# Kernel optimization log

Measured on AMD Instinct MI355X. Metric: run time of the kernel, lower is better.

The kernel has to match this reference:

```python
import jax, jax.numpy as jnp
from jax import lax

D_MODEL = 2048
BATCH = 2
SEQ = 4096
DEPTH = 4

GRID_W = 64
RET_HEADS = 8
RET_DK = 128
RET_DV = 128
RET_CHUNK = 128
ROPE_THETA = 10000.0
NA_HEADS = 8
NA_DH = 128
NA_WIN_ROWS = 8
NA_WIN_COLS = 16
SC_WIDTH = 1024
SC_WIDTH_K = 3
CF_WIDTH = 1024
CF_WIDTH_K = 31
D_FF = 4 * D_MODEL
N_BRANCH = 4
EPS = 1e-6

IN_SPLITS = (RET_HEADS * RET_DK, RET_HEADS * RET_DK, RET_HEADS * RET_DV, RET_HEADS * RET_DV,
             NA_HEADS * NA_DH, NA_HEADS * NA_DH, NA_HEADS * NA_DH,
             SC_WIDTH, SC_WIDTH, SC_WIDTH,
             2 * CF_WIDTH,
             N_BRANCH * D_MODEL)
D_IN = (2 * RET_HEADS * RET_DK + 2 * RET_HEADS * RET_DV + 3 * NA_HEADS * NA_DH
        + 3 * SC_WIDTH + 2 * CF_WIDTH + N_BRANCH * D_MODEL)


def rms_norm(x, g):
    xf = x.astype(jnp.float32)
    y = xf * lax.rsqrt(jnp.mean(xf * xf, axis=-1, keepdims=True) + EPS)
    return (y * g.astype(jnp.float32)).astype(x.dtype)


def layer_norm(x, g, b):
    xf = x.astype(jnp.float32)
    mu = jnp.mean(xf, axis=-1, keepdims=True)
    var = jnp.mean(jnp.square(xf - mu), axis=-1, keepdims=True)
    y = (xf - mu) * lax.rsqrt(var + EPS)
    return (y * g.astype(jnp.float32) + b.astype(jnp.float32)).astype(x.dtype)


def split_cols(z, sizes):
    outs, start = [], 0
    for s in sizes:
        outs.append(z[..., start:start + s])
        start += s
    return outs


def rope(x, pos):
    half = x.shape[-1] // 2
    inv = ROPE_THETA ** (-jnp.arange(half, dtype=jnp.float32) / half)
    ang = pos.astype(jnp.float32)[:, None] * inv[None, :]
    cos = jnp.cos(ang)[None, :, None, :]
    sin = jnp.sin(ang)[None, :, None, :]
    x1 = x[..., :half].astype(jnp.float32)
    x2 = x[..., half:].astype(jnp.float32)
    return jnp.concatenate([x1 * cos - x2 * sin, x1 * sin + x2 * cos], axis=-1)


def depthwise_conv(x, w):
    k = w.shape[0]
    return lax.conv_general_dilated(
        x, w[:, None, :].astype(x.dtype), (1,), [(k // 2, k // 2)],
        dimension_numbers=('NWC', 'WIO', 'NWC'), feature_group_count=x.shape[-1])


def retention_scan(q, k, v, log_gamma, include_diag):
    b, t, h, dk = q.shape
    dv = v.shape[-1]
    c = RET_CHUNK
    n = t // c
    qc = q.reshape(b, n, c, h, dk).transpose(1, 0, 3, 2, 4)
    kc = k.reshape(b, n, c, h, dk).transpose(1, 0, 3, 2, 4)
    vc = v.reshape(b, n, c, h, dv).transpose(1, 0, 3, 2, 4)
    j = jnp.arange(c, dtype=jnp.float32)
    diff = j[:, None] - j[None, :]
    mask = (diff >= 0) if include_diag else (diff > 0)
    inner_decay = jnp.where(mask[None], jnp.exp(log_gamma[:, None, None] * jnp.where(mask, diff, 0.0)[None]), 0.0)
    q_decay = jnp.exp(log_gamma[:, None] * (j[None, :] + 1.0))
    k_decay = jnp.exp(log_gamma[:, None] * (c - 1.0 - j[None, :]))
    chunk_decay = jnp.exp(log_gamma * c)

    def step(state, xs):
        qi, ki, vi = xs
        s = jnp.einsum('bhqd,bhkd->bhqk', qi, ki) * inner_decay
        inner = jnp.einsum('bhqk,bhkv->bhqv', s, vi)
        cross = jnp.einsum('bhqd,bhdv->bhqv', qi * q_decay[..., None], state)
        state = chunk_decay[:, None, None] * state + jnp.einsum('bhkd,bhkv->bhdv', ki * k_decay[..., None], vi)
        return state, inner + cross

    state0 = jnp.zeros((b, h, dk, dv), jnp.float32)
    _, out = lax.scan(step, state0, (qc, kc, vc))
    return out.transpose(1, 0, 3, 2, 4).reshape(b, t, h, dv)


def retention_branch(rq, rk, rv, rg, decay_logit_f, decay_logit_b, pos):
    b, t, _ = rq.shape
    q = rope(rq.reshape(b, t, RET_HEADS, RET_DK), pos)
    k = rope(rk.reshape(b, t, RET_HEADS, RET_DK), pos) * (RET_DK ** -0.5)
    v = rv.reshape(b, t, RET_HEADS, RET_DV).astype(jnp.float32)
    lg_f = jax.nn.log_sigmoid(decay_logit_f.astype(jnp.float32))
    lg_b = jax.nn.log_sigmoid(decay_logit_b.astype(jnp.float32))
    y_f = retention_scan(q, k, v, lg_f, True)
    y_b = jnp.flip(retention_scan(jnp.flip(q, 1), jnp.flip(k, 1), jnp.flip(v, 1), lg_b, False), 1)
    y = y_f + y_b
    mu = jnp.mean(y, axis=-1, keepdims=True)
    var = jnp.mean(jnp.square(y - mu), axis=-1, keepdims=True)
    y = ((y - mu) * lax.rsqrt(var + EPS)).reshape(b, t, RET_HEADS * RET_DV)
    return jax.nn.silu(rg) * y.astype(rg.dtype)


def neighborhood_attention(nq, nk, nv, rpb):
    b, t, _ = nq.shape
    rows = t // GRID_W
    kr = min(NA_WIN_ROWS, rows)
    kc = NA_WIN_COLS
    qg = nq.reshape(b, rows, GRID_W, NA_HEADS, NA_DH)
    kg = nk.reshape(b, rows, GRID_W, NA_HEADS, NA_DH)
    vg = nv.reshape(b, rows, GRID_W, NA_HEADS, NA_DH)
    cols = jnp.arange(GRID_W)
    col_start = jnp.clip(cols - kc // 2, 0, GRID_W - kc)
    col_idx = col_start[:, None] + jnp.arange(kc)[None, :]
    dc = col_idx - cols[:, None] + (NA_WIN_COLS - 1)
    rpb32 = rpb.astype(jnp.float32)
    scale = NA_DH ** -0.5

    def one_row(r):
        row_start = jnp.clip(r - kr // 2, 0, rows - kr)
        q_r = lax.dynamic_index_in_dim(qg, r, axis=1, keepdims=False)
        k_rows = lax.dynamic_slice_in_dim(kg, row_start, kr, axis=1)
        v_rows = lax.dynamic_slice_in_dim(vg, row_start, kr, axis=1)
        k_win = k_rows[:, :, col_idx]
        v_win = v_rows[:, :, col_idx]
        dr = row_start + jnp.arange(kr) - r + (NA_WIN_ROWS - 1)
        bias = rpb32[:, dr[:, None, None], dc[None, :, :]]
        s = jnp.einsum('bqhd,brqkhd->bhqrk', q_r, k_win).astype(jnp.float32) * scale
        s = s + bias.transpose(0, 2, 1, 3)[None]
        p = jax.nn.softmax(s.reshape(b, NA_HEADS, GRID_W, kr * kc), axis=-1)
        p = p.reshape(b, NA_HEADS, GRID_W, kr, kc).astype(v_win.dtype)
        return jnp.einsum('bhqrk,brqkhd->bqhd', p, v_win)

    out = lax.map(one_row, jnp.arange(rows))
    return out.transpose(1, 0, 2, 3, 4).reshape(b, t, NA_HEADS * NA_DH)


def hybrid_mixer(h, w_in, dec_f, dec_b, rpb, sc_w, cf_w, cf_g, cf_b, w_ret_o, w_na_o, w_sc_o, w_cf_o, w_o, pos):
    b, t, _ = h.shape
    z = jnp.einsum('btd,de->bte', h, w_in)
    rq, rk, rv, rg, nq, nk, nv, s_b, s_c, s_x, c_glu, g_br = split_cols(z, IN_SPLITS)
    y_ret = retention_branch(rq, rk, rv, rg, dec_f, dec_b, pos)
    y_na = neighborhood_attention(nq, nk, nv, rpb)
    y_sc = s_b * depthwise_conv(s_c * s_x, sc_w)
    a, g = jnp.split(c_glu, 2, axis=-1)
    y_cf = jax.nn.silu(layer_norm(depthwise_conv(a * jax.nn.sigmoid(g), cf_w), cf_g, cf_b))
    gates = jax.nn.sigmoid(g_br.reshape(b, t, N_BRANCH, D_MODEL))
    merged = (gates[:, :, 0] * jnp.einsum('btk,kd->btd', y_ret, w_ret_o)
              + gates[:, :, 1] * jnp.einsum('btk,kd->btd', y_na, w_na_o)
              + gates[:, :, 2] * jnp.einsum('btk,kd->btd', y_sc, w_sc_o)
              + gates[:, :, 3] * jnp.einsum('btk,kd->btd', y_cf, w_cf_o))
    return jnp.einsum('btd,de->bte', merged, w_o)


def setup_inputs(seed: int = 0) -> dict:
    key = jax.random.key(seed)
    ks = jax.random.split(key, 24)
    f32 = jnp.float32
    nrm = lambda k, shape, s: jax.random.normal(k, shape, f32) * s
    base_logit = jnp.log(2.0 ** (5.0 + jnp.arange(RET_HEADS, dtype=f32)) - 1.0)
    return {
        "x": nrm(ks[0], (BATCH, SEQ, D_MODEL), 1.0),
        "c": nrm(ks[1], (BATCH, D_MODEL), 1.0),
        "w_ada": nrm(ks[2], (DEPTH, D_MODEL, 6 * D_MODEL), D_MODEL ** -0.5),
        "b_ada": nrm(ks[3], (DEPTH, 6 * D_MODEL), 0.02),
        "g_pre_mix": 1.0 + nrm(ks[4], (DEPTH, D_MODEL), 0.05),
        "g_post_mix": 1.0 + nrm(ks[5], (DEPTH, D_MODEL), 0.05),
        "g_pre_mlp": 1.0 + nrm(ks[6], (DEPTH, D_MODEL), 0.05),
        "g_post_mlp": 1.0 + nrm(ks[7], (DEPTH, D_MODEL), 0.05),
        "w_in": nrm(ks[8], (DEPTH, D_MODEL, D_IN), D_MODEL ** -0.5),
        "ret_decay_fwd": base_logit[None] + nrm(ks[9], (DEPTH, RET_HEADS), 0.1),
        "ret_decay_bwd": base_logit[None] + nrm(ks[10], (DEPTH, RET_HEADS), 0.1),
        "na_rpb": nrm(ks[11], (DEPTH, NA_HEADS, 2 * NA_WIN_ROWS - 1, 2 * NA_WIN_COLS - 1), 0.1),
        "sc_conv": nrm(ks[12], (DEPTH, SC_WIDTH_K, SC_WIDTH), SC_WIDTH_K ** -0.5),
        "cf_conv": nrm(ks[13], (DEPTH, CF_WIDTH_K, CF_WIDTH), CF_WIDTH_K ** -0.5),
        "cf_ln_g": 1.0 + nrm(ks[14], (DEPTH, CF_WIDTH), 0.05),
        "cf_ln_b": nrm(ks[15], (DEPTH, CF_WIDTH), 0.02),
        "w_ret_o": nrm(ks[16], (DEPTH, RET_HEADS * RET_DV, D_MODEL), (RET_HEADS * RET_DV) ** -0.5),
        "w_na_o": nrm(ks[17], (DEPTH, NA_HEADS * NA_DH, D_MODEL), (NA_HEADS * NA_DH) ** -0.5),
        "w_sc_o": nrm(ks[18], (DEPTH, SC_WIDTH, D_MODEL), SC_WIDTH ** -0.5),
        "w_cf_o": nrm(ks[19], (DEPTH, CF_WIDTH, D_MODEL), CF_WIDTH ** -0.5),
        "w_o": nrm(ks[20], (DEPTH, D_MODEL, D_MODEL), D_MODEL ** -0.5),
        "w_ff1": nrm(ks[21], (DEPTH, D_MODEL, D_FF), D_MODEL ** -0.5),
        "w_ff2": nrm(ks[22], (DEPTH, D_FF, D_MODEL), D_FF ** -0.5),
    }


def reference(x, c, w_ada, b_ada, g_pre_mix, g_post_mix, g_pre_mlp, g_post_mlp, w_in,
              ret_decay_fwd, ret_decay_bwd, na_rpb, sc_conv, cf_conv, cf_ln_g, cf_ln_b,
              w_ret_o, w_na_o, w_sc_o, w_cf_o, w_o, w_ff1, w_ff2):
    t = x.shape[1]
    pos = jnp.arange(t, dtype=jnp.int32)
    c_act = jax.nn.silu(c)
    for l in range(DEPTH):
        mod = jnp.einsum('bd,de->be', c_act, w_ada[l]) + b_ada[l]
        sh1, sc1, ga1, sh2, sc2, ga2 = jnp.split(mod[:, None, :], 6, axis=-1)
        h = rms_norm(x, g_pre_mix[l]) * (1 + sc1) + sh1
        y = hybrid_mixer(h, w_in[l], ret_decay_fwd[l], ret_decay_bwd[l], na_rpb[l], sc_conv[l], cf_conv[l],
                         cf_ln_g[l], cf_ln_b[l], w_ret_o[l], w_na_o[l], w_sc_o[l], w_cf_o[l], w_o[l], pos)
        x = x + ga1 * rms_norm(y, g_post_mix[l])
        h = rms_norm(x, g_pre_mlp[l]) * (1 + sc2) + sh2
        u = jnp.square(jax.nn.relu(jnp.einsum('btd,df->btf', h, w_ff1[l])))
        y = jnp.einsum('btf,fd->btd', u, w_ff2[l])
        x = x + ga2 * rms_norm(y, g_post_mlp[l])
    return x
```

## Files before the change

kernel.hip:

```cpp
#include <hip/hip_runtime.h>
#include <cstdio>
#include <cstdint>

#define LAS __attribute__((address_space(3)))
#define GAS __attribute__((address_space(1)))
#ifndef MK_SINGLE_LAUNCH
#define MK_SINGLE_LAUNCH 1
#endif

typedef unsigned short bf16;
typedef short bf16x8 __attribute__((ext_vector_type(8)));
typedef float f32x4 __attribute__((ext_vector_type(4)));
typedef float f32x2 __attribute__((ext_vector_type(2)));
typedef unsigned u32x4 __attribute__((ext_vector_type(4)));
typedef unsigned u32x2 __attribute__((ext_vector_type(2)));

__device__ __forceinline__ unsigned pk_bf16(float lo, float hi) { unsigned r; asm("v_cvt_pk_bf16_f32 %0, %1, %2" : "=v"(r) : "v"(lo), "v"(hi)); return r; }
__device__ __forceinline__ float bf_lo(unsigned w) { return __uint_as_float(w << 16); }
__device__ __forceinline__ float bf_hi(unsigned w) { return __uint_as_float(w & 0xffff0000u); }
__device__ __forceinline__ float fsigmoid(float x) { return __builtin_amdgcn_rcpf(1.0f + __expf(-x)); }
__device__ __forceinline__ float wave_sum(float v) {
#pragma unroll
    for (int o = 1; o < 64; o <<= 1) v += __shfl_xor(v, o);
    return v;
}
#define MFMA16(a, b, c) __builtin_amdgcn_mfma_f32_16x16x32_bf16((a), (b), (c), 0, 0, 0)
#define LDS_WAIT() asm volatile("s_waitcnt lgkmcnt(0)" ::: "memory")
#define VM_WAIT() asm volatile("s_waitcnt vmcnt(0)" ::: "memory")

namespace pg8 {
#define PG8_LAS __attribute__((address_space(3)))
typedef unsigned short bf16_t;
constexpr int BM = 256, BK = 64, HALF = 128, HTB = HALF * BK * 2, STAGE_BYTES = 8 * HTB, NXCD = 8, WGM = 8;

__host__ __device__ __forceinline__ int lds_byte(int r, int c) { const int st = (r >> 4) * 2 + (c >> 5), rr = r & 15, cc = c & 31, ob = rr * 64 + cc * 2; return st * 1024 + (ob ^ (((ob >> 9) & 1) << 5)); }
__host__ __device__ __forceinline__ void stage_rc(int b, int& R, int& C) { const int st = b / 1024, sb = b % 1024, swz = sb ^ (((sb >> 9) & 1) << 5); R = (st >> 1) * 16 + swz / 64; C = (st & 1) * 32 + (swz % 64) / 2; }
__host__ __device__ __forceinline__ int perm32(int rho) { const int n = rho >> 4, i = rho & 15; return 8 * (i >> 2) + 4 * n + (i & 3); }

struct Unit { int pm, pn; };
struct Gemm { const bf16_t* A; const bf16_t* Bt; int M, N, K; };

struct StaticOrder {
    int nM, nN, nwg, G, c;
    __host__ __device__ void init(int M, int N, int G_, int c_) { nM = M / BM; nN = N / BM; nwg = nM * nN; G = G_; c = c_; }
    __host__ __device__ bool next(int i, Unit& u) const {
        const long L = (long)i * G + c; if (L >= nwg) return false;
        int wgid = (int)L; { const int q = nwg / NXCD, r = nwg % NXCD, xcd = wgid % NXCD, off = wgid / NXCD; wgid = (xcd < r ? xcd * (q + 1) : r * (q + 1) + (xcd - r) * q) + off; }
        const int nig = WGM * nN, gid = wgid / nig, fm = gid * WGM, gsz = (nM - fm) < WGM ? (nM - fm) : WGM;
        u.pm = fm + ((wgid % nig) % gsz); u.pn = (wgid % nig) / gsz; return true;
    }
    __device__ __forceinline__ void a_ready(const Unit&) const {}
    __device__ __forceinline__ void done(const Unit&) const {}
};

struct EpiF32 {
    static constexpr bool PERM = false, AFTER_DRAIN = false, KHOOK = false;
    float* C; int ldc;
    __device__ __forceinline__ void operator()(const f32x4 (&acc)[2][2][4][2], const Unit& u, int wr, int wc, int fr, int fq) const {
// ... 314 lines not shown
            const int l = it / I_L; int r = it - l * I_L;
            if (r < I_IN) { transpose_item(a.in[8] + (size_t)l * D * DIN, DIN, (bf16*)(ws + WS_WIN) + (size_t)l * DIN * D, D, 0, scr, r / 640, r % 640, lane); continue; } r -= I_IN;
            if (r < 4 * I_BR) { const int br = r / I_BR, rr = r % I_BR;
                transpose_item(a.in[16 + br] + (size_t)l * 1024 * D, D, (bf16*)(ws + WS_WCAT) + (size_t)l * D * YCW, YCW, 1024 * br, scr, rr / 64, rr % 64, lane); continue; } r -= 4 * I_BR;
            if (r < I_O) { transpose_item(a.in[20] + (size_t)l * D * D, D, (bf16*)(ws + WS_WO) + (size_t)l * D * D, D, 0, scr, r / 64, r % 64, lane); continue; } r -= I_O;
            if (r < I_1) { transpose_item(a.in[21] + (size_t)l * D * DFF, DFF, (bf16*)(ws + WS_W1) + (size_t)l * DFF * D, D, 0, scr, r / 256, r % 256, lane); continue; } r -= I_1;
            transpose_item(a.in[22] + (size_t)l * DFF * D, D, (bf16*)(ws + WS_W2) + (size_t)l * D * DFF, DFF, 0, scr, r / 64, r % 64, lane);
        }
    }
    __syncthreads();
    {
        LAS float* cact = (LAS float*)lds;
        LAS float* red = (LAS float*)(lds + 16384);
        const float* c = a.in[1];
        for (int i = tid; i < 2 * D; i += 512) { const float v = c[i]; cact[i] = v * fsigmoid(v) ; }
        __syncthreads();
        for (int it = bid; it < DEPTH * 48; it += G) {
            const int l = it / 48, cb = it % 48;
            const float* W = a.in[2] + (size_t)l * D * MODW + cb * 256 + 4 * lane;
            f32x4 a0 = {0.f, 0.f, 0.f, 0.f}, a1 = {0.f, 0.f, 0.f, 0.f};
            const int kb = wave * 256;
#pragma unroll 8
            for (int k = 0; k < 256; ++k) { const f32x4 w = *(const f32x4*)(W + (size_t)(kb + k) * MODW); a0 += w * cact[kb + k]; a1 += w * cact[D + kb + k]; }
            *(LAS f32x4*)(red + (wave * 2 + 0) * 256 + 4 * lane) = a0;
            *(LAS f32x4*)(red + (wave * 2 + 1) * 256 + 4 * lane) = a1;
            __syncthreads();
            { const int b = tid >> 8, col = tid & 255; float s = a.in[3][(size_t)l * MODW + cb * 256 + col];
#pragma unroll
              for (int w = 0; w < 8; ++w) s += red[(w * 2 + b) * 256 + col];
              ((float*)(ws + WS_MOD))[((size_t)l * 2 + b) * MODW + cb * 256 + col] = s; }
            __syncthreads();
        }
    }
    {
        f32x2* tab = (f32x2*)(ws + WS_ROPE);
        for (int e = bid * 512 + tid; e < T * 64; e += G * 512) {
            const int pos = e >> 6, i = e & 63;
            double inv = 1.0; const double rr = 0.8659643233600653;
            for (int k = 0; k < i; ++k) inv *= rr;
            const double ang = (double)pos * inv;
            const double n = __builtin_rint(ang * 0.6366197723675814);
            double r = __builtin_fma(-n, 1.5707963267948966, ang); r = __builtin_fma(-n, 6.123233995736766e-17, r);
            const double r2 = r * r;
            const double sn = r * (1.0 + r2 * (-1.0 / 6 + r2 * (1.0 / 120 + r2 * (-1.0 / 5040 + r2 * (1.0 / 362880 + r2 * (-1.0 / 39916800 + r2 * (1.0 / 6227020800.0)))))));
            const double cs = 1.0 + r2 * (-0.5 + r2 * (1.0 / 24 + r2 * (-1.0 / 720 + r2 * (1.0 / 40320 + r2 * (-1.0 / 3628800 + r2 * (1.0 / 479001600 + r2 * (-1.0 / 87178291200.0)))))));
            const int q = (int)((long long)n & 3);
            double co, si;
            if (q == 0) { co = cs; si = sn; } else if (q == 1) { co = -sn; si = cs; } else if (q == 2) { co = -cs; si = -sn; } else { co = sn; si = -cs; }
            tab[e] = (f32x2){(float)co, (float)si};
        }
    }
}

__device__ __forceinline__ void norm_rows(const float* xsrc, float* xdst, const float* y, const float* ga  , const float* gpost,
                                          bool do_h, const float* sc, const float* sh, const float* gpre, bf16* hout, int gw, int NGW, int lane) {
    for (int row = gw; row < M; row += NGW) {
        const int b = row >> 12;
        const f32x4* xr = (const f32x4*)(xsrc + (size_t)row * D) + lane;
        f32x4 xv[8];
#pragma unroll
        for (int j = 0; j < 8; ++j) xv[j] = xr[64 * j];
        if (y) {
            const f32x4* yr = (const f32x4*)(y + (size_t)row * D) + lane;
            f32x4 yv[8]; float ss = 0.f;
#pragma unroll
            for (int j = 0; j < 8; ++j) { yv[j] = yr[64 * j]; ss += (yv[j].x * yv[j].x + yv[j].y * yv[j].y) + (yv[j].z * yv[j].z + yv[j].w * yv[j].w); }
            ss = wave_sum(ss);
            const float r = 1.0f / sqrtf(ss * (1.0f / D) + EPS);
            const f32x4* gar = (const f32x4*)(ga + (size_t)b * MODW) + lane; const f32x4* gp = (const f32x4*)gpost + lane;
#pragma unroll
            for (int j = 0; j < 8; ++j) xv[j] += gar[64 * j] * ((yv[j] * r) * gp[64 * j]);
        }
        f32x4* xw = (f32x4*)(xdst + (size_t)row * D) + lane;
#pragma unroll
        for (int j = 0; j < 8; ++j) xw[64 * j] = xv[j];
        if (do_h) {
            float ss = 0.f;
#pragma unroll
            for (int j = 0; j < 8; ++j) ss += (xv[j].x * xv[j].x + xv[j].y * xv[j].y) + (xv[j].z * xv[j].z + xv[j].w * xv[j].w);
            ss = wave_sum(ss);
            const float r = 1.0f / sqrtf(ss * (1.0f / D) + EPS);
            const f32x4* scr = (const f32x4*)(sc + (size_t)b * MODW) + lane; const f32x4* shr = (const f32x4*)(sh + (size_t)b * MODW) + lane; const f32x4* gp = (const f32x4*)gpre + lane;
            u32x2* ho = (u32x2*)(hout + (size_t)row * D) + lane;
#pragma unroll
            for (int j = 0; j < 8; ++j) { const f32x4 hv = ((xv[j] * r) * gp[64 * j]) * (scr[64 * j] + 1.0f) + shr[64 * j];
                u32x2 w; w.x = pk_bf16(hv.x, hv.y); w.y = pk_bf16(hv.z, hv.w); ho[64 * j] = w; }
        }
    }
}

constexpr int CT = 16;
__device__ __forceinline__ void conv_units(const bf16* Z, bf16* YC, const float* scw, const float* cfw, const float* cfg, const float* cfb,
                                           LAS unsigned char* lds, int tid, int lane, int wave, int bid, int G) {
    const unsigned c00 = 2u * (unsigned)tid;
    LAS unsigned char* U = lds;
    LAS float* red = (LAS float*)(lds + (CT + 30) * 2048);
    LAS float* tot = red + 8 * 2 * CT;
    for (int u = bid; u < M / CT; u += G) {
        const int row0 = CT * u, b = row0 >> 12, ts = row0 & 4095;
        unsigned c0 = c00; asm volatile("" : "+v"(c0));
        const bf16* Zb = Z + (size_t)b * T * DIN;
        for (int it = tid; it < (CT + 30) * 128; it += 512) {
            const int row = it >> 7, ch = it & 127, tok = ts - 15 + row;
            u32x4 o = {0u, 0u, 0u, 0u};
            if (tok >= 0 && tok < T) {
                const u32x4 av = *(const u32x4*)(Zb + (size_t)tok * DIN + ZC_CA + 8 * ch), gv = *(const u32x4*)(Zb + (size_t)tok * DIN + ZC_CG + 8 * ch);
                o.x = pk_bf16(bf_lo(av.x) * fsigmoid(bf_lo(gv.x)), bf_hi(av.x) * fsigmoid(bf_hi(gv.x)));
                o.y = pk_bf16(bf_lo(av.y) * fsigmoid(bf_lo(gv.y)), bf_hi(av.y) * fsigmoid(bf_hi(gv.y)));
                o.z = pk_bf16(bf_lo(av.z) * fsigmoid(bf_lo(gv.z)), bf_hi(av.z) * fsigmoid(bf_hi(gv.z)));
                o.w = pk_bf16(bf_lo(av.w) * fsigmoid(bf_lo(gv.w)), bf_hi(av.w) * fsigmoid(bf_hi(gv.w)));
            }
            *(LAS u32x4*)(U + row * 2048 + ch * 16) = o;
        }
        __syncthreads();
        float w[31][2];
#pragma unroll
        for (int k = 0; k < 31; ++k) { const f32x2 t = *(const f32x2*)((cfw + k * 1024) + c0); w[k][0] = t.x; w[k][1] = t.y; }
        float acc[CT][2];
#pragma unroll
        for (int t = 0; t < CT; ++t) { acc[t][0] = 0.f; acc[t][1] = 0.f; }
#pragma unroll
        for (int j = 0; j < CT + 30; ++j) {
            const unsigned uv = *(const LAS unsigned*)(U + (j * 2048u + c0 * 2u));
            const float u0 = bf_lo(uv), u1 = bf_hi(uv);
#pragma unroll
            for (int t = 0; t < CT; ++t) { const int k = j - t; if (k >= 0 && k <= 30) { acc[t][0] += w[k][0] * u0; acc[t][1] += w[k][1] * u1; } }
            if ((j & 7) == 7) asm volatile("" ::: "memory");
        }
        const f32x2 lg = *(const f32x2*)(cfg + c0), lb = *(const f32x2*)(cfb + c0);
        float st[2 * CT];
#pragma unroll
        for (int t = 0; t < CT; ++t) { st[t] = wave_sum(acc[t][0] + acc[t][1]); st[CT + t] = wave_sum(acc[t][0] * acc[t][0] + acc[t][1] * acc[t][1]); }
        if (lane == 0) {
#pragma unroll
            for (int i = 0; i < 2 * CT; ++i) red[wave * 2 * CT + i] = st[i]; }
        __syncthreads();
        if (tid < 2 * CT) { float s = 0.f;
#pragma unroll
            for (int wv = 0; wv < 8; ++wv) s += red[wv * 2 * CT + tid];
            tot[tid] = s; }
        __syncthreads();
#pragma unroll
        for (int t = 0; t < CT; ++t) {
            const float mu = tot[t] * (1.0f / 1024), var = fmaxf(tot[CT + t] * (1.0f / 1024) - mu * mu, 0.f), rs = 1.0f / sqrtf(var + EPS);
            float y0 = (acc[t][0] - mu) * rs * lg.x + lb.x, y1 = (acc[t][1] - mu) * rs * lg.y + lb.y;
            y0 *= fsigmoid(y0); y1 *= fsigmoid(y1);
            *(unsigned*)(YC + (size_t)(row0 + t) * YCW + YC_CF + c0) = pk_bf16(y0, y1);
        }
        LAS float* P = (LAS float*)U;
        for (int it = tid; it < (CT + 2) * 128; it += 512) {
            const int row = it >> 7, ch = it & 127, tok = ts - 1 + row;
            f32x4 p0 = {0.f, 0.f, 0.f, 0.f}, p1 = {0.f, 0.f, 0.f, 0.f};
            if (tok >= 0 && tok < T) {
                const u32x4 cv = *(const u32x4*)(Zb + (size_t)tok * DIN + ZC_SC + 8 * ch), xv = *(const u32x4*)(Zb + (size_t)tok * DIN + ZC_SX + 8 * ch);
                p0 = (f32x4){bf_lo(cv.x) * bf_lo(xv.x), bf_hi(cv.x) * bf_hi(xv.x), bf_lo(cv.y) * bf_lo(xv.y), bf_hi(cv.y) * bf_hi(xv.y)};
                p1 = (f32x4){bf_lo(cv.z) * bf_lo(xv.z), bf_hi(cv.z) * bf_hi(xv.z), bf_lo(cv.w) * bf_lo(xv.w), bf_hi(cv.w) * bf_hi(xv.w)};
            }
            *(LAS f32x4*)(P + row * 1024 + ch * 8) = p0; *(LAS f32x4*)(P + row * 1024 + ch * 8 + 4) = p1;
        }
        __syncthreads();
        {
            float w3[3][2];
#pragma unroll
            for (int k = 0; k < 3; ++k) { const f32x2 t = *(const f32x2*)((scw + k * 1024) + c0); w3[k][0] = t.x; w3[k][1] = t.y; }
            f32x2 pa = *(const LAS f32x2*)(P + 0 * 1024 + c0), pb = *(const LAS f32x2*)(P + 1 * 1024 + c0);
            for (int t = 0; t < CT; ++t) {
                const f32x2 pc = *(const LAS f32x2*)(P + (t + 2) * 1024 + c0);
                const unsigned sb2 = *(const unsigned*)(Zb + (size_t)(ts + t) * DIN + ZC_SB + c0);
                const float o0 = w3[0][0] * pa.x + w3[1][0] * pb.x + w3[2][0] * pc.x;
                const float o1 = w3[0][1] * pa.y + w3[1][1] * pb.y + w3[2][1] * pc.y;
                *(unsigned*)(YC + (size_t)(row0 + t) * YCW + YC_SC + c0) = pk_bf16(bf_lo(sb2) * o0, bf_hi(sb2) * o1);
                pa = pb; pb = pc;
            }
        }
        __syncthreads();
    }
}

__device__ __forceinline__ float log2_sigmoid(float x) { return -log1pf(expf(-x)) * 1.4426950408889634f; }
constexpr int RP = 136 * 2;

__device__ __forceinline__ void ret_local_units(const bf16* Z, const f32x2* rope, const float* dec_f, const float* dec_b, float* LST,
                                                LAS unsigned char* lds, int tid, int lane, int wave, int bid, int G) {
    LAS unsigned char* Ktf = lds; LAS unsigned char* Ktb = lds + 128 * RP; LAS unsigned char* Vt = lds + 2 * 128 * RP;
    const int fr = lane & 15, g = lane >> 4;
    for (int u = bid; u < 16 * NCH; u += G) {
        const int chunk = u & 31, bh = u >> 5, b = bh >> 3, h = bh & 7;
        const float lf2 = log2_sigmoid(dec_f[h]), lb2 = log2_sigmoid(dec_b[h]);
        const size_t rowb = (size_t)b * T + chunk * 128;
#pragma unroll
        for (int rep = 0; rep < 2; ++rep) {
            const int it = tid + 512 * rep, j = it & 127, c = it >> 7;
            const bf16* zr = Z + (rowb + j) * DIN + ZC_RK + h * 128 + 8 * c;
            const u32x4 k1 = *(const u32x4*)zr, k2 = *(const u32x4*)(zr + 64);
            const f32x4* cs = (const f32x4*)(rope + (size_t)(chunk * 128 + j) * 64 + 8 * c);
            const f32x4 cs0 = cs[0], cs1 = cs[1], cs2 = cs[2], cs3 = cs[3];
            const float cosv[8] = {cs0.x, cs0.z, cs1.x, cs1.z, cs2.x, cs2.z, cs3.x, cs3.z}, sinv[8] = {cs0.y, cs0.w, cs1.y, cs1.w, cs2.y, cs2.w, cs3.y, cs3.w};
            const unsigned k1w[4] = {k1.x, k1.y, k1.z, k1.w}, k2w[4] = {k2.x, k2.y, k2.z, k2.w};
            const float df = exp2f(lf2 * (float)(127 - j)) * 0.08838834764831845f, db = exp2f(lb2 * (float)j) * 0.08838834764831845f;
#pragma unroll
            for (int e = 0; e < 8; ++e) {
                const float x1 = (e & 1) ? bf_hi(k1w[e >> 1]) : bf_lo(k1w[e >> 1]), x2 = (e & 1) ? bf_hi(k2w[e >> 1]) : bf_lo(k2w[e >> 1]);
                const float o1 = x1 * cosv[e] - x2 * sinv[e], o2 = x1 * sinv[e] + x2 * cosv[e];
                const unsigned pf = pk_bf16(o1 * df, o2 * df), pb = pk_bf16(o1 * db, o2 * db);
                *(LAS bf16*)(Ktf + (8 * c + e) * RP + 2 * j) = (bf16)(pf & 0xffffu); *(LAS bf16*)(Ktf + (64 + 8 * c + e) * RP + 2 * j) = (bf16)(pf >> 16);
                *(LAS bf16*)(Ktb + (8 * c + e) * RP + 2 * j) = (bf16)(pb & 0xffffu); *(LAS bf16*)(Ktb + (64 + 8 * c + e) * RP + 2 * j) = (bf16)(pb >> 16);
            }
        }
#pragma unroll
        for (int rep = 0; rep < 4; ++rep) {
            const int it = tid + 512 * rep, j = it & 127, c = it >> 7;
// ... 131 lines not shown
#pragma unroll
            for (int i = 0; i < 8; ++i) {
                f32x4 c = {0.f, 0.f, 0.f, 0.f};
#pragma unroll
                for (int ks = 0; ks < 4; ++ks) { const bf16x8 a = *(const bf16x8*)(Sb + (size_t)(16 * i) * 128 + 32 * ks); c = MFMA16(a, qf[ks], c); }
                o[i] += c * qd;
            }
        }
        float s1 = 0.f;
#pragma unroll
        for (int i = 0; i < 8; ++i) s1 += (o[i].x + o[i].y) + (o[i].z + o[i].w);
        s1 += __shfl_xor(s1, 16); s1 += __shfl_xor(s1, 32);
        const float mu = s1 * (1.0f / 128);
        float s2 = 0.f;
#pragma unroll
        for (int i = 0; i < 8; ++i) { const f32x4 dd = o[i] - mu; s2 += (dd.x * dd.x + dd.y * dd.y) + (dd.z * dd.z + dd.w * dd.w); }
        s2 += __shfl_xor(s2, 16); s2 += __shfl_xor(s2, 32);
        const float rs = 1.0f / sqrtf(s2 * (1.0f / 128) + EPS);
        const bf16* rgp = Z + (rowb + q) * DIN + ZC_RG + h * 128 + 4 * g;
        bf16* yo = YC + (rowb + q) * YCW + YC_RET + h * 128 + 4 * g;
#pragma unroll
        for (int i = 0; i < 8; ++i) {
            const u32x2 rg = *(const u32x2*)(rgp + 16 * i);
            const float g0 = bf_lo(rg.x), g1 = bf_hi(rg.x), g2 = bf_lo(rg.y), g3 = bf_hi(rg.y);
            u32x2 w; w.x = pk_bf16(g0 * fsigmoid(g0) * ((o[i].x - mu) * rs), g1 * fsigmoid(g1) * ((o[i].y - mu) * rs));
            w.y = pk_bf16(g2 * fsigmoid(g2) * ((o[i].z - mu) * rs), g3 * fsigmoid(g3) * ((o[i].w - mu) * rs));
            *(u32x2*)(yo + 16 * i) = w;
        }
        __syncthreads();
    }
}

constexpr int NP = 72 * 2;
__device__ __forceinline__ void na_units(const bf16* Z, const float* rpb  , bf16* YC, LAS unsigned char* lds, int tid, int lane, int wave, int bid, int G) {
    LAS unsigned char* Kl = lds;
    LAS unsigned char* Vt = lds + 64 * RP;
    LAS unsigned char* Pl = lds + 64 * RP + 128 * NP + wave * 16 * NP;
    LAS float* bias = (LAS float*)(lds + 64 * RP + 128 * NP + 8 * 16 * NP);
    const int fr = lane & 15, g = lane >> 4;
    for (int u = bid; u < 16 * 32; u += G) {
        const int rp = u & 31, bh = u >> 5, b = bh >> 3, h = bh & 7, r0 = 2 * rp;
        for (int i = tid; i < 465; i += 512) bias[i] = rpb[h * 465 + i];
        const int qr = r0 + (wave >> 2), c = 16 * (wave & 3) + fr;
        const size_t rowq = (size_t)b * T + qr * 64 + c;
        bf16x8 qf[4];
#pragma unroll
        for (int ks = 0; ks < 4; ++ks) qf[ks] = *(const bf16x8*)(Z + rowq * DIN + ZC_NQ + h * 128 + 32 * ks + 8 * g);
        const int rs_q = min(max(qr - 4, 0), 56), cs_q = min(max(c - 8, 0), 48);
        const int kr_lo = min(max(r0 - 4, 0), 56), kr_hi = min(max(r0 - 3, 0), 56) + 7;
        float m_run = -INFINITY, l_run = 0.f;
        f32x4 o[8];
#pragma unroll
        for (int i = 0; i < 8; ++i) o[i] = (f32x4){0.f, 0.f, 0.f, 0.f};
        for (int kr = kr_lo; kr <= kr_hi; ++kr) {
            const size_t rowk = (size_t)b * T + kr * 64;
#pragma unroll
            for (int rep = 0; rep < 2; ++rep) { const int it = tid + 512 * rep, kc = it >> 4, ch = it & 15;
                *(LAS u32x4*)(Kl + kc * RP + 16 * ch) = *(const u32x4*)(Z + (rowk + kc) * DIN + ZC_NK + h * 128 + 8 * ch); }
#pragma unroll
            for (int rep = 0; rep < 2; ++rep) { const int it = tid + 512 * rep, kc = it & 63, ch = it >> 6;
                const u32x4 v = *(const u32x4*)(Z + (rowk + kc) * DIN + ZC_NV + h * 128 + 8 * ch);
                const unsigned vw[4] = {v.x, v.y, v.z, v.w};
#pragma unroll
                for (int e = 0; e < 8; ++e) *(LAS bf16*)(Vt + (8 * ch + e) * NP + 2 * kc) = (bf16)((e & 1) ? (vw[e >> 1] >> 16) : (vw[e >> 1] & 0xffffu)); }
            __syncthreads();
            if (kr >= rs_q && kr < rs_q + 8) {
                float s[4][4]; float mx = -INFINITY;
#pragma unroll
                for (int kt = 0; kt < 4; ++kt) {
                    f32x4 a4 = {0.f, 0.f, 0.f, 0.f};
#pragma unroll
                    for (int ks = 0; ks < 4; ++ks) { const bf16x8 a = *(const LAS bf16x8*)(Kl + (16 * kt + fr) * RP + (32 * ks + 8 * g) * 2); a4 = MFMA16(a, qf[ks], a4); }
#pragma unroll
                    for (int r = 0; r < 4; ++r) { const int kc = 16 * kt + 4 * g + r; const bool valid = (kc >= cs_q) && (kc < cs_q + 16);
                        const int bi = valid ? ((kr - qr + 7) * 31 + (kc - c + 15)) : 0;
                        const float sv = valid ? (a4[r] * 0.08838834764831845f + bias[bi]) : -INFINITY; s[kt][r] = sv; mx = fmaxf(mx, sv); }
                }
                mx = fmaxf(mx, __shfl_xor(mx, 16)); mx = fmaxf(mx, __shfl_xor(mx, 32));
                const float m_new = fmaxf(m_run, mx), alpha = __expf(m_run - m_new);
                float ps = 0.f;
#pragma unroll
                for (int kt = 0; kt < 4; ++kt) {
#pragma unroll
                    for (int r = 0; r < 4; ++r) { s[kt][r] = __expf(s[kt][r] - m_new); ps += s[kt][r]; }
                    u32x2 w; w.x = pk_bf16(s[kt][0], s[kt][1]); w.y = pk_bf16(s[kt][2], s[kt][3]);
                    *(LAS u32x2*)(Pl + fr * NP + (16 * kt + 4 * g) * 2) = w;
                }
                ps += __shfl_xor(ps, 16); ps += __shfl_xor(ps, 32);
                l_run = l_run * alpha + ps; m_run = m_new;
#pragma unroll
                for (int i = 0; i < 8; ++i) o[i] *= alpha;
                LDS_WAIT();
#pragma unroll
                for (int ks = 0; ks < 2; ++ks) {
                    const bf16x8 pb = *(const LAS bf16x8*)(Pl + fr * NP + (32 * ks + 8 * g) * 2);
#pragma unroll
                    for (int i = 0; i < 8; ++i) { const bf16x8 a = *(const LAS bf16x8*)(Vt + (16 * i + fr) * NP + (32 * ks + 8 * g) * 2); o[i] = MFMA16(a, pb, o[i]); }
                }
            }
            __syncthreads();
        }
        const float inv = 1.0f / l_run;
        bf16* yo = YC + rowq * YCW + YC_NA + h * 128 + 4 * g;
#pragma unroll
        for (int i = 0; i < 8; ++i) { u32x2 w; w.x = pk_bf16(o[i].x * inv, o[i].y * inv); w.y = pk_bf16(o[i].z * inv, o[i].w * inv); *(u32x2*)(yo + 16 * i) = w; }
    }
}

#define PH_BEGIN() int wave = wave0; asm volatile("" : "+s"(wave)); const int lane = lane_id(); const int tid = wave * 64 + lane; \
    int G = G0, bid = bid0; asm volatile("" : "+s"(G), "+s"(bid)); unsigned char* ws = args.ws; asm volatile("" : "+s"(ws)); \
    LAS unsigned char* lds = lds0; asm volatile("" : "+s"(lds)); (void)lane; (void)wave; (void)G; (void)bid; (void)ws; (void)lds
__global__ void __launch_bounds__(512, 2) fwd(Args args) {
    extern __shared__ __attribute__((aligned(16))) unsigned char lds_raw[];
    LAS unsigned char* lds0 = (LAS unsigned char*)lds_raw;
    const int wave0 = __builtin_amdgcn_readfirstlane(threadIdx.x >> 6);
    const int G0 = gridDim.x, bid0 = blockIdx.x;
    volatile LAS unsigned* MISC = (volatile LAS unsigned*)(lds0 + MISC_OFF);
    for (int u = wave0 * 64 + lane_id(); u < (LDS_BYTES - LDSCTL_OFF) / 4; u += 512) ((LAS unsigned*)(lds0 + LDSCTL_OFF))[u] = 0u;
    __syncthreads();
    const int lo = args.ph_lo, hi = args.ph_hi;
    XcdBarrier bar; bar.bar = (unsigned*)(args.ws + WS_CTL) + CW_BAR; bar.x = 0; bar.st = nullptr; bar.wave = wave0;
    if (hi - lo > 1) bar = xcd_barrier_post((unsigned*)(args.ws + WS_CTL) + CW_BAR, MISC + 8, wave0);
#define IN(k) (lo <= (k) && (k) < hi)
#define SEAM(k) do { if (IN((k) + 1)) { XcdBarrier bb_ = bar; asm volatile("" : "+s"(bb_.bar), "+s"(bb_.x), "+s"(bb_.wave)); xcd_barrier(bb_); } } while (0)

    if (IN(0)) { PH_BEGIN(); phase_prologue(args, lds, tid, lane, wave, bid, G); SEAM(0); }
    if (IN(1)) {
        PH_BEGIN(); const float* MOD = (const float*)(ws + WS_MOD);
        norm_rows(args.in[0], args.out, nullptr, nullptr, nullptr, true, MOD + 1 * D, MOD + 0 * D, args.in[4], (bf16*)(ws + WS_H), bid * 8 + wave, G * 8, lane);
        SEAM(1);
    }
#define LAYER_BODY(l) do { \
        const int p0 = 2 + 10 * l; \
        if (IN(p0 + 0)) { \
            PH_BEGIN(); \
            pg8::Gemm g{(const bf16*)(ws + WS_H), (const bf16*)(ws + WS_WIN) + (size_t)l * DIN * D, M, DIN, D}; pg8::StaticOrder S; S.init(M, DIN, G, bid); \
            pg8::EpiBf16<2> E{(bf16*)(ws + WS_Z), DIN, ZC_GATE / 256}; \
            pg8::gemm_phase<pg8::EpiBf16<2>, pg8::StaticOrder, true, true>(lds, g, S, E, tid); \
            SEAM(p0 + 0); \
        } \
        if (IN(p0 + 1)) { \
            PH_BEGIN(); \
            ret_local_units((const bf16*)(ws + WS_Z), (const f32x2*)(ws + WS_ROPE), args.in[9] + l * NH, args.in[10] + l * NH, (float*)(ws + WS_LST), lds, tid, lane, wave, bid, G); \
            conv_units((const bf16*)(ws + WS_Z), (bf16*)(ws + WS_YCAT), args.in[12] + (size_t)l * 3 * 1024, args.in[13] + (size_t)l * 31 * 1024, args.in[14] + (size_t)l * 1024, args.in[15] + (size_t)l * 1024, lds, tid, lane, wave, bid, G); \
            SEAM(p0 + 1); \
        } \
        if (IN(p0 + 2)) { \
            PH_BEGIN(); \
            ret_scan((const float*)(ws + WS_LST), (bf16*)(ws + WS_SST), args.in[9] + l * NH, args.in[10] + l * NH, tid, bid, G); \
            na_units((const bf16*)(ws + WS_Z), args.in[11] + (size_t)l * NH * 465, (bf16*)(ws + WS_YCAT), lds, tid, lane, wave, bid, G); \
            SEAM(p0 + 2); \
        } \
        if (IN(p0 + 3)) { \
            PH_BEGIN(); \
            ret_out_units((const bf16*)(ws + WS_Z), (const f32x2*)(ws + WS_ROPE), args.in[9] + l * NH, args.in[10] + l * NH, (const bf16*)(ws + WS_SST), (bf16*)(ws + WS_YCAT), lds, tid, lane, wave, bid, G); \
            SEAM(p0 + 3); \
        } \
        if (IN(p0 + 4)) { \
            PH_BEGIN(); \
            pg8::Gemm g{(const bf16*)(ws + WS_YCAT), (const bf16*)(ws + WS_WCAT) + (size_t)l * D * YCW, M, D, YCW}; pg8::StaticOrder S; S.init(M, D, G, bid); \
            pg8::EpiMerge E{(const bf16*)(ws + WS_Z) + ZC_GATE, DIN, (bf16*)(ws + WS_MERGED), D}; \
            pg8::gemm_phase<pg8::EpiMerge, pg8::StaticOrder, false, true>(lds, g, S, E, tid); \
            SEAM(p0 + 4); \
        } \
        if (IN(p0 + 5)) { \
            PH_BEGIN(); \
            pg8::Gemm g{(const bf16*)(ws + WS_MERGED), (const bf16*)(ws + WS_WO) + (size_t)l * D * D, M, D, D}; pg8::StaticOrder S; S.init(M, D, G, bid); \
            pg8::EpiF32 E{(float*)(ws + WS_Y), D}; \
            pg8::gemm_phase<pg8::EpiF32, pg8::StaticOrder, false, true>(lds, g, S, E, tid); \
            SEAM(p0 + 5); \
        } \
        if (IN(p0 + 6)) { \
            PH_BEGIN(); const float* modl = (const float*)(ws + WS_MOD) + (size_t)l * 2 * MODW; \
            norm_rows(args.out, args.out, (const float*)(ws + WS_Y), modl + 2 * D, args.in[5] + (size_t)l * D, true, modl + 4 * D, modl + 3 * D, args.in[6] + (size_t)l * D, (bf16*)(ws + WS_H), bid * 8 + wave, G * 8, lane); \
            SEAM(p0 + 6); \
        } \
        if (IN(p0 + 7)) { \
            PH_BEGIN(); \
            pg8::Gemm g{(const bf16*)(ws + WS_H), (const bf16*)(ws + WS_W1) + (size_t)l * DFF * D, M, DFF, D}; pg8::StaticOrder S; S.init(M, DFF, G, bid); \
            pg8::EpiBf16<1> E{(bf16*)(ws + WS_U), DFF, 0}; \
            pg8::gemm_phase<pg8::EpiBf16<1>, pg8::StaticOrder, true, true>(lds, g, S, E, tid); \
            SEAM(p0 + 7); \
        } \
        if (IN(p0 + 8)) { \
            PH_BEGIN(); \
            pg8::Gemm g{(const bf16*)(ws + WS_U), (const bf16*)(ws + WS_W2) + (size_t)l * D * DFF, M, D, DFF}; pg8::StaticOrder S; S.init(M, D, G, bid); \
            pg8::EpiF32 E{(float*)(ws + WS_Y), D}; \
            pg8::gemm_phase<pg8::EpiF32, pg8::StaticOrder, false, true>(lds, g, S, E, tid); \
            SEAM(p0 + 8); \
        } \
        if (IN(p0 + 9)) { \
            PH_BEGIN(); const float* modl = (const float*)(ws + WS_MOD) + (size_t)l * 2 * MODW; \
            const bool nh = (l + 1 < DEPTH); const float* modn = (const float*)(ws + WS_MOD) + (size_t)(nh ? l + 1 : l) * 2 * MODW; \
            norm_rows(args.out, args.out, (const float*)(ws + WS_Y), modl + 5 * D, args.in[7] + (size_t)l * D, nh, modn + 1 * D, modn + 0 * D, args.in[4] + (size_t)(nh ? l + 1 : l) * D, (bf16*)(ws + WS_H), bid * 8 + wave, G * 8, lane); \
            SEAM(p0 + 9); \
        } \
    } while (0)
    LAYER_BODY(0); LAYER_BODY(1); LAYER_BODY(2); LAYER_BODY(3);
#undef IN
#undef SEAM
}

extern "C" void kernel_launch(void* const* d_in, const int* in_sizes, int n_in, void* d_out, int out_size, void* d_ws, size_t ws_size, hipStream_t stream) {
    static int grid = 0;
    if (grid == 0) {
        if (n_in != 23 || out_size != M * D || ws_size < WS_END) { fprintf(stderr, "kernel_launch: unexpected problem (n_in %d, out %d, ws %zu)\n", n_in, out_size, ws_size); grid = -1; return; }
        int dev = 0, cus = 0, per_cu = 0;
        if (hipGetDevice(&dev) != hipSuccess || hipDeviceGetAttribute(&cus, hipDeviceAttributeMultiprocessorCount, dev) != hipSuccess) { grid = -1; return; }
        if (hipFuncSetAttribute((const void*)fwd, hipFuncAttributeMaxDynamicSharedMemorySize, LDS_BYTES) != hipSuccess) { fprintf(stderr, "kernel_launch: hipFuncSetAttribute failed\n"); grid = -1; return; }
        if (hipOccupancyMaxActiveBlocksPerMultiprocessor(&per_cu, (const void*)fwd, 512, LDS_BYTES) != hipSuccess || per_cu < 1) fprintf(stderr, "kernel_launch: occupancy query says %d\n", per_cu);
        (void)hipGetLastError();
        grid = cus;
    }
    if (grid < 0) return;
    (void)hipMemsetAsync((char*)d_ws + WS_CTL, 0, CTL_ZERO_BYTES, stream);
    Args a{};
    for (int i = 0; i < 23; ++i) a.in[i] = (const float*)d_in[i];
    a.out = (float*)d_out; a.ws = (unsigned char*)d_ws;
#if MK_SINGLE_LAUNCH
    a.ph_lo = 0; a.ph_hi = N_PHASES;
    hipLaunchKernelGGL(fwd, dim3(grid), dim3(512), LDS_BYTES, stream, a);
#else
    for (int p = 0; p < N_PHASES; ++p) { a.ph_lo = p; a.ph_hi = p + 1; hipLaunchKernelGGL(fwd, dim3(grid), dim3(512), LDS_BYTES, stream, a); }
#endif
}
```

Before: 6.797 ms.

## Store Y in bf16, batch conv staging loads, prefetch NA K/V, add phase repeat macros

Result: no change. 6.701 ms (-1.4%).

```diff
diff --git a/kernel.hip b/kernel.hip
--- a/kernel.hip
+++ b/kernel.hip
@@ -4,6 +4,15 @@
 
 #define LAS __attribute__((address_space(3)))
 #define GAS __attribute__((address_space(1)))
+#define REP_G1 1
+#define REP_M1 1
+#define REP_M2 1
+#define REP_M3 1
+#define REP_G2 1
+#define REP_G3 1
+#define REP_G4 1
+#define REP_G5 1
+#define REP_PRO 1
 #ifndef MK_SINGLE_LAUNCH
 #define MK_SINGLE_LAUNCH 1
 #endif
@@ -424,7 +433,7 @@
     }
 }
 
-__device__ __forceinline__ void norm_rows(const float* xsrc, float* xdst, const float* y, const float* ga  , const float* gpost,
+__device__ __forceinline__ void norm_rows(const float* xsrc, float* xdst, const bf16* y, const float* ga  , const float* gpost,
                                           bool do_h, const float* sc, const float* sh, const float* gpre, bf16* hout, int gw, int NGW, int lane) {
     for (int row = gw; row < M; row += NGW) {
         const int b = row >> 12;
@@ -433,10 +442,11 @@
 #pragma unroll
         for (int j = 0; j < 8; ++j) xv[j] = xr[64 * j];
         if (y) {
-            const f32x4* yr = (const f32x4*)(y + (size_t)row * D) + lane;
+            const u32x2* yr = (const u32x2*)(y + (size_t)row * D) + lane;
             f32x4 yv[8]; float ss = 0.f;
 #pragma unroll
-            for (int j = 0; j < 8; ++j) { yv[j] = yr[64 * j]; ss += (yv[j].x * yv[j].x + yv[j].y * yv[j].y) + (yv[j].z * yv[j].z + yv[j].w * yv[j].w); }
+            for (int j = 0; j < 8; ++j) { const u32x2 w = yr[64 * j]; yv[j] = (f32x4){bf_lo(w.x), bf_hi(w.x), bf_lo(w.y), bf_hi(w.y)};
+                ss += (yv[j].x * yv[j].x + yv[j].y * yv[j].y) + (yv[j].z * yv[j].z + yv[j].w * yv[j].w); }
             ss = wave_sum(ss);
             const float r = 1.0f / sqrtf(ss * (1.0f / D) + EPS);
             const f32x4* gar = (const f32x4*)(ga + (size_t)b * MODW) + lane; const f32x4* gp = (const f32x4*)gpost + lane;
@@ -472,17 +482,23 @@
         const int row0 = CT * u, b = row0 >> 12, ts = row0 & 4095;
         unsigned c0 = c00; asm volatile("" : "+v"(c0));
         const bf16* Zb = Z + (size_t)b * T * DIN;
-        for (int it = tid; it < (CT + 30) * 128; it += 512) {
-            const int row = it >> 7, ch = it & 127, tok = ts - 15 + row;
-            u32x4 o = {0u, 0u, 0u, 0u};
-            if (tok >= 0 && tok < T) {
-                const u32x4 av = *(const u32x4*)(Zb + (size_t)tok * DIN + ZC_CA + 8 * ch), gv = *(const u32x4*)(Zb + (size_t)tok * DIN + ZC_CG + 8 * ch);
-                o.x = pk_bf16(bf_lo(av.x) * fsigmoid(bf_lo(gv.x)), bf_hi(av.x) * fsigmoid(bf_hi(gv.x)));
-                o.y = pk_bf16(bf_lo(av.y) * fsigmoid(bf_lo(gv.y)), bf_hi(av.y) * fsigmoid(bf_hi(gv.y)));
-                o.z = pk_bf16(bf_lo(av.z) * fsigmoid(bf_lo(gv.z)), bf_hi(av.z) * fsigmoid(bf_hi(gv.z)));
-                o.w = pk_bf16(bf_lo(av.w) * fsigmoid(bf_lo(gv.w)), bf_hi(av.w) * fsigmoid(bf_hi(gv.w)));
-            }
-            *(LAS u32x4*)(U + row * 2048 + ch * 16) = o;
+        for (int it0 = tid; it0 < (CT + 30) * 128; it0 += 4 * 512) {
+            u32x4 av[4], gv[4]; bool ok[4];
+#pragma unroll
+            for (int q = 0; q < 4; ++q) { const int it = it0 + 512 * q, row = it >> 7, ch = it & 127, tok = ts - 15 + row;
+                ok[q] = (it < (CT + 30) * 128) && tok >= 0 && tok < T; av[q] = (u32x4){0u, 0u, 0u, 0u}; gv[q] = av[q];
+                if (ok[q]) { av[q] = *(const u32x4*)(Zb + (size_t)tok * DIN + ZC_CA + 8 * ch); gv[q] = *(const u32x4*)(Zb + (size_t)tok * DIN + ZC_CG + 8 * ch); } }
+#pragma unroll
+            for (int q = 0; q < 4; ++q) { const int it = it0 + 512 * q, row = it >> 7, ch = it & 127;
+                if (it < (CT + 30) * 128) {
+                    u32x4 o = {0u, 0u, 0u, 0u};
+                    if (ok[q]) {
+                        o.x = pk_bf16(bf_lo(av[q].x) * fsigmoid(bf_lo(gv[q].x)), bf_hi(av[q].x) * fsigmoid(bf_hi(gv[q].x)));
+                        o.y = pk_bf16(bf_lo(av[q].y) * fsigmoid(bf_lo(gv[q].y)), bf_hi(av[q].y) * fsigmoid(bf_hi(gv[q].y)));
+                        o.z = pk_bf16(bf_lo(av[q].z) * fsigmoid(bf_lo(gv[q].z)), bf_hi(av[q].z) * fsigmoid(bf_hi(gv[q].z)));
+                        o.w = pk_bf16(bf_lo(av[q].w) * fsigmoid(bf_lo(gv[q].w)), bf_hi(av[q].w) * fsigmoid(bf_hi(gv[q].w)));
+                    }
+                    *(LAS u32x4*)(U + row * 2048 + ch * 16) = o; } }
         }
         __syncthreads();
         float w[31][2];
@@ -520,15 +536,18 @@
             *(unsigned*)(YC + (size_t)(row0 + t) * YCW + YC_CF + c0) = pk_bf16(y0, y1);
         }
         LAS float* P = (LAS float*)U;
-        for (int it = tid; it < (CT + 2) * 128; it += 512) {
-            const int row = it >> 7, ch = it & 127, tok = ts - 1 + row;
-            f32x4 p0 = {0.f, 0.f, 0.f, 0.f}, p1 = {0.f, 0.f, 0.f, 0.f};
-            if (tok >= 0 && tok < T) {
-                const u32x4 cv = *(const u32x4*)(Zb + (size_t)tok * DIN + ZC_SC + 8 * ch), xv = *(const u32x4*)(Zb + (size_t)tok * DIN + ZC_SX + 8 * ch);
-                p0 = (f32x4){bf_lo(cv.x) * bf_lo(xv.x), bf_hi(cv.x) * bf_hi(xv.x), bf_lo(cv.y) * bf_lo(xv.y), bf_hi(cv.y) * bf_hi(xv.y)};
-                p1 = (f32x4){bf_lo(cv.z) * bf_lo(xv.z), bf_hi(cv.z) * bf_hi(xv.z), bf_lo(cv.w) * bf_lo(xv.w), bf_hi(cv.w) * bf_hi(xv.w)};
-            }
-            *(LAS f32x4*)(P + row * 1024 + ch * 8) = p0; *(LAS f32x4*)(P + row * 1024 + ch * 8 + 4) = p1;
+        for (int it0 = tid; it0 < (CT + 2) * 128; it0 += 5 * 512) {
+            u32x4 cv[5], xv[5]; bool ok[5];
+#pragma unroll
+            for (int q = 0; q < 5; ++q) { const int it = it0 + 512 * q, row = it >> 7, ch = it & 127, tok = ts - 1 + row;
+                ok[q] = (it < (CT + 2) * 128) && tok >= 0 && tok < T; cv[q] = (u32x4){0u, 0u, 0u, 0u}; xv[q] = cv[q];
+                if (ok[q]) { cv[q] = *(const u32x4*)(Zb + (size_t)tok * DIN + ZC_SC + 8 * ch); xv[q] = *(const u32x4*)(Zb + (size_t)tok * DIN + ZC_SX + 8 * ch); } }
+#pragma unroll
+            for (int q = 0; q < 5; ++q) { const int it = it0 + 512 * q, row = it >> 7, ch = it & 127;
+                if (it < (CT + 2) * 128) {
+                    const f32x4 p0 = {bf_lo(cv[q].x) * bf_lo(xv[q].x), bf_hi(cv[q].x) * bf_hi(xv[q].x), bf_lo(cv[q].y) * bf_lo(xv[q].y), bf_hi(cv[q].y) * bf_hi(xv[q].y)};
+                    const f32x4 p1 = {bf_lo(cv[q].z) * bf_lo(xv[q].z), bf_hi(cv[q].z) * bf_hi(xv[q].z), bf_lo(cv[q].w) * bf_lo(xv[q].w), bf_hi(cv[q].w) * bf_hi(xv[q].w)};
+                    *(LAS f32x4*)(P + row * 1024 + ch * 8) = p0; *(LAS f32x4*)(P + row * 1024 + ch * 8 + 4) = p1; } }
         }
         __syncthreads();
         {
@@ -766,18 +785,27 @@
         f32x4 o[8];
 #pragma unroll
         for (int i = 0; i < 8; ++i) o[i] = (f32x4){0.f, 0.f, 0.f, 0.f};
+        u32x4 kreg[2], vreg[2];
+        { const size_t rowk = (size_t)b * T + kr_lo * 64;
+#pragma unroll
+          for (int rep = 0; rep < 2; ++rep) { const int it = tid + 512 * rep;
+              kreg[rep] = *(const u32x4*)(Z + (rowk + (it >> 4)) * DIN + ZC_NK + h * 128 + 8 * (it & 15));
+              vreg[rep] = *(const u32x4*)(Z + (rowk + (it & 63)) * DIN + ZC_NV + h * 128 + 8 * (it >> 6)); } }
         for (int kr = kr_lo; kr <= kr_hi; ++kr) {
-            const size_t rowk = (size_t)b * T + kr * 64;
 #pragma unroll
             for (int rep = 0; rep < 2; ++rep) { const int it = tid + 512 * rep, kc = it >> 4, ch = it & 15;
-                *(LAS u32x4*)(Kl + kc * RP + 16 * ch) = *(const u32x4*)(Z + (rowk + kc) * DIN + ZC_NK + h * 128 + 8 * ch); }
+                *(LAS u32x4*)(Kl + kc * RP + 16 * ch) = kreg[rep]; }
 #pragma unroll
             for (int rep = 0; rep < 2; ++rep) { const int it = tid + 512 * rep, kc = it & 63, ch = it >> 6;
-                const u32x4 v = *(const u32x4*)(Z + (rowk + kc) * DIN + ZC_NV + h * 128 + 8 * ch);
-                const unsigned vw[4] = {v.x, v.y, v.z, v.w};
+                const unsigned vw[4] = {vreg[rep].x, vreg[rep].y, vreg[rep].z, vreg[rep].w};
 #pragma unroll
                 for (int e = 0; e < 8; ++e) *(LAS bf16*)(Vt + (8 * ch + e) * NP + 2 * kc) = (bf16)((e & 1) ? (vw[e >> 1] >> 16) : (vw[e >> 1] & 0xffffu)); }
             __syncthreads();
+            if (kr < kr_hi) { const size_t rowk = (size_t)b * T + (kr + 1) * 64;
+#pragma unroll
+                for (int rep = 0; rep < 2; ++rep) { const int it = tid + 512 * rep;
+                    kreg[rep] = *(const u32x4*)(Z + (rowk + (it >> 4)) * DIN + ZC_NK + h * 128 + 8 * (it & 15));
+                    vreg[rep] = *(const u32x4*)(Z + (rowk + (it & 63)) * DIN + ZC_NV + h * 128 + 8 * (it >> 6)); } }
             if (kr >= rs_q && kr < rs_q + 8) {
                 float s[4][4]; float mx = -INFINITY;
 #pragma unroll
@@ -838,7 +866,7 @@
 #define IN(k) (lo <= (k) && (k) < hi)
 #define SEAM(k) do { if (IN((k) + 1)) { XcdBarrier bb_ = bar; asm volatile("" : "+s"(bb_.bar), "+s"(bb_.x), "+s"(bb_.wave)); xcd_barrier(bb_); } } while (0)
 
-    if (IN(0)) { PH_BEGIN(); phase_prologue(args, lds, tid, lane, wave, bid, G); SEAM(0); }
+    if (IN(0)) { PH_BEGIN(); for (int rep_ = 0; rep_ < REP_PRO; ++rep_) phase_prologue(args, lds, tid, lane, wave, bid, G); SEAM(0); }
     if (IN(1)) {
         PH_BEGIN(); const float* MOD = (const float*)(ws + WS_MOD);
         norm_rows(args.in[0], args.out, nullptr, nullptr, nullptr, true, MOD + 1 * D, MOD + 0 * D, args.in[4], (bf16*)(ws + WS_H), bid * 8 + wave, G * 8, lane);
@@ -850,63 +878,63 @@
             PH_BEGIN(); \
             pg8::Gemm g{(const bf16*)(ws + WS_H), (const bf16*)(ws + WS_WIN) + (size_t)l * DIN * D, M, DIN, D}; pg8::StaticOrder S; S.init(M, DIN, G, bid); \
             pg8::EpiBf16<2> E{(bf16*)(ws + WS_Z), DIN, ZC_GATE / 256}; \
-            pg8::gemm_phase<pg8::EpiBf16<2>, pg8::StaticOrder, true, true>(lds, g, S, E, tid); \
+            for (int rep_ = 0; rep_ < REP_G1; ++rep_) pg8::gemm_phase<pg8::EpiBf16<2>, pg8::StaticOrder, true, true>(lds, g, S, E, tid); \
             SEAM(p0 + 0); \
         } \
         if (IN(p0 + 1)) { \
             PH_BEGIN(); \
-            ret_local_units((const bf16*)(ws + WS_Z), (const f32x2*)(ws + WS_ROPE), args.in[9] + l * NH, args.in[10] + l * NH, (float*)(ws + WS_LST), lds, tid, lane, wave, bid, G); \
-            conv_units((const bf16*)(ws + WS_Z), (bf16*)(ws + WS_YCAT), args.in[12] + (size_t)l * 3 * 1024, args.in[13] + (size_t)l * 31 * 1024, args.in[14] + (size_t)l * 1024, args.in[15] + (size_t)l * 1024, lds, tid, lane, wave, bid, G); \
+            for (int rep_ = 0; rep_ < REP_M1; ++rep_) { ret_local_units((const bf16*)(ws + WS_Z), (const f32x2*)(ws + WS_ROPE), args.in[9] + l * NH, args.in[10] + l * NH, (float*)(ws + WS_LST), lds, tid, lane, wave, bid, G); \
+            conv_units((const bf16*)(ws + WS_Z), (bf16*)(ws + WS_YCAT), args.in[12] + (size_t)l * 3 * 1024, args.in[13] + (size_t)l * 31 * 1024, args.in[14] + (size_t)l * 1024, args.in[15] + (size_t)l * 1024, lds, tid, lane, wave, bid, G); } \
             SEAM(p0 + 1); \
         } \
         if (IN(p0 + 2)) { \
             PH_BEGIN(); \
-            ret_scan((const float*)(ws + WS_LST), (bf16*)(ws + WS_SST), args.in[9] + l * NH, args.in[10] + l * NH, tid, bid, G); \
-            na_units((const bf16*)(ws + WS_Z), args.in[11] + (size_t)l * NH * 465, (bf16*)(ws + WS_YCAT), lds, tid, lane, wave, bid, G); \
+            for (int rep_ = 0; rep_ < REP_M2; ++rep_) { ret_scan((const float*)(ws + WS_LST), (bf16*)(ws + WS_SST), args.in[9] + l * NH, args.in[10] + l * NH, tid, bid, G); \
+            na_units((const bf16*)(ws + WS_Z), args.in[11] + (size_t)l * NH * 465, (bf16*)(ws + WS_YCAT), lds, tid, lane, wave, bid, G); } \
             SEAM(p0 + 2); \
         } \
         if (IN(p0 + 3)) { \
             PH_BEGIN(); \
-            ret_out_units((const bf16*)(ws + WS_Z), (const f32x2*)(ws + WS_ROPE), args.in[9] + l * NH, args.in[10] + l * NH, (const bf16*)(ws + WS_SST), (bf16*)(ws + WS_YCAT), lds, tid, lane, wave, bid, G); \
+            for (int rep_ = 0; rep_ < REP_M3; ++rep_) ret_out_units((const bf16*)(ws + WS_Z), (const f32x2*)(ws + WS_ROPE), args.in[9] + l * NH, args.in[10] + l * NH, (const bf16*)(ws + WS_SST), (bf16*)(ws + WS_YCAT), lds, tid, lane, wave, bid, G); \
             SEAM(p0 + 3); \
         } \
         if (IN(p0 + 4)) { \
             PH_BEGIN(); \
             pg8::Gemm g{(const bf16*)(ws + WS_YCAT), (const bf16*)(ws + WS_WCAT) + (size_t)l * D * YCW, M, D, YCW}; pg8::StaticOrder S; S.init(M, D, G, bid); \
             pg8::EpiMerge E{(const bf16*)(ws + WS_Z) + ZC_GATE, DIN, (bf16*)(ws + WS_MERGED), D}; \
-            pg8::gemm_phase<pg8::EpiMerge, pg8::StaticOrder, false, true>(lds, g, S, E, tid); \
+            for (int rep_ = 0; rep_ < REP_G2; ++rep_) pg8::gemm_phase<pg8::EpiMerge, pg8::StaticOrder, false, true>(lds, g, S, E, tid); \
             SEAM(p0 + 4); \
         } \
         if (IN(p0 + 5)) { \
             PH_BEGIN(); \
             pg8::Gemm g{(const bf16*)(ws + WS_MERGED), (const bf16*)(ws + WS_WO) + (size_t)l * D * D, M, D, D}; pg8::StaticOrder S; S.init(M, D, G, bid); \
-            pg8::EpiF32 E{(float*)(ws + WS_Y), D}; \
-            pg8::gemm_phase<pg8::EpiF32, pg8::StaticOrder, false, true>(lds, g, S, E, tid); \
+            pg8::EpiBf16<0> E{(bf16*)(ws + WS_Y), D, 0}; \
+            for (int rep_ = 0; rep_ < REP_G3; ++rep_) pg8::gemm_phase<pg8::EpiBf16<0>, pg8::StaticOrder, false, true>(lds, g, S, E, tid); \
             SEAM(p0 + 5); \
         } \
         if (IN(p0 + 6)) { \
             PH_BEGIN(); const float* modl = (const float*)(ws + WS_MOD) + (size_t)l * 2 * MODW; \
-            norm_rows(args.out, args.out, (const float*)(ws + WS_Y), modl + 2 * D, args.in[5] + (size_t)l * D, true, modl + 4 * D, modl + 3 * D, args.in[6] + (size_t)l * D, (bf16*)(ws + WS_H), bid * 8 + wave, G * 8, lane); \
+            norm_rows(args.out, args.out, (const bf16*)(ws + WS_Y), modl + 2 * D, args.in[5] + (size_t)l * D, true, modl + 4 * D, modl + 3 * D, args.in[6] + (size_t)l * D, (bf16*)(ws + WS_H), bid * 8 + wave, G * 8, lane); \
             SEAM(p0 + 6); \
         } \
         if (IN(p0 + 7)) { \
             PH_BEGIN(); \
             pg8::Gemm g{(const bf16*)(ws + WS_H), (const bf16*)(ws + WS_W1) + (size_t)l * DFF * D, M, DFF, D}; pg8::StaticOrder S; S.init(M, DFF, G, bid); \
             pg8::EpiBf16<1> E{(bf16*)(ws + WS_U), DFF, 0}; \
-            pg8::gemm_phase<pg8::EpiBf16<1>, pg8::StaticOrder, true, true>(lds, g, S, E, tid); \
+            for (int rep_ = 0; rep_ < REP_G4; ++rep_) pg8::gemm_phase<pg8::EpiBf16<1>, pg8::StaticOrder, true, true>(lds, g, S, E, tid); \
             SEAM(p0 + 7); \
         } \
         if (IN(p0 + 8)) { \
             PH_BEGIN(); \
             pg8::Gemm g{(const bf16*)(ws + WS_U), (const bf16*)(ws + WS_W2) + (size_t)l * D * DFF, M, D, DFF}; pg8::StaticOrder S; S.init(M, D, G, bid); \
-            pg8::EpiF32 E{(float*)(ws + WS_Y), D}; \
-            pg8::gemm_phase<pg8::EpiF32, pg8::StaticOrder, false, true>(lds, g, S, E, tid); \
+            pg8::EpiBf16<0> E{(bf16*)(ws + WS_Y), D, 0}; \
+            for (int rep_ = 0; rep_ < REP_G5; ++rep_) pg8::gemm_phase<pg8::EpiBf16<0>, pg8::StaticOrder, false, true>(lds, g, S, E, tid); \
             SEAM(p0 + 8); \
         } \
         if (IN(p0 + 9)) { \
             PH_BEGIN(); const float* modl = (const float*)(ws + WS_MOD) + (size_t)l * 2 * MODW; \
             const bool nh = (l + 1 < DEPTH); const float* modn = (const float*)(ws + WS_MOD) + (size_t)(nh ? l + 1 : l) * 2 * MODW; \
-            norm_rows(args.out, args.out, (const float*)(ws + WS_Y), modl + 5 * D, args.in[7] + (size_t)l * D, nh, modn + 1 * D, modn + 0 * D, args.in[4] + (size_t)(nh ? l + 1 : l) * D, (bf16*)(ws + WS_H), bid * 8 + wave, G * 8, lane); \
+            norm_rows(args.out, args.out, (const bf16*)(ws + WS_Y), modl + 5 * D, args.in[7] + (size_t)l * D, nh, modn + 1 * D, modn + 0 * D, args.in[4] + (size_t)(nh ? l + 1 : l) * D, (bf16*)(ws + WS_H), bid * 8 + wave, G * 8, lane); \
             SEAM(p0 + 9); \
         } \
     } while (0)
```
